# Kernel optimization log

Hardware: AMD Instinct MI355X
Metric: run time of the kernel (lower is better)

Reference implementation:

```python
import functools
import jax, jax.numpy as jnp
from jax import lax
import numpy as np

D_MODEL = 1024
BATCH = 2
SEQ = 16384
DEPTH = 1
DEC_BATCH = 32
DEC_SEQ = 16
PAST_LEN = 2048

CHUNK = 64
N_META = 16
GLA_HEADS = 4
GLA_DK = 128
GLA_DV = 256
GLA_RANK = 16
GLA_TAU = 16.0
GLA_BLOCK = 64
DSA_HEADS = 16
DSA_KV_HEADS = 4
DSA_HEAD_DIM = 64
DSA_GROUP = DSA_HEADS // DSA_KV_HEADS
DSA_SCALE = DSA_HEAD_DIM ** -0.5
IDX_HEADS = 8
IDX_DIM = 64
IDX_W_SCALE = (IDX_HEADS ** -0.5) * (IDX_DIM ** -0.5)
TOPK_MAX = 256
Q_BLOCK = 128
NORM_EPS = 1e-5
ALPHA = (2.0 * DEPTH) ** 0.25
BETA = (8.0 * DEPTH) ** -0.25
GLA_QK = GLA_HEADS * GLA_DK
GLA_V = GLA_HEADS * GLA_DV
DSA_Q = DSA_HEADS * DSA_HEAD_DIM
DSA_KV = DSA_KV_HEADS * DSA_HEAD_DIM
IDX_Q = IDX_HEADS * IDX_DIM
SPLITS = (GLA_QK, GLA_QK, GLA_V, GLA_RANK, GLA_V,
          DSA_Q, DSA_KV, DSA_KV, IDX_Q, IDX_DIM, IDX_HEADS, DSA_Q,
          D_MODEL, D_MODEL)
IN_COLS = sum(SPLITS)
SPLIT_OFFSETS = tuple(int(o) for o in np.cumsum(SPLITS)[:-1])


def layer_norm(x, g, b):
    xf = x.astype(jnp.float32)
    mu = jnp.mean(xf, axis=-1, keepdims=True)
    xc = xf - mu
    var = jnp.mean(xc * xc, axis=-1, keepdims=True)
    return (xc * lax.rsqrt(var + NORM_EPS) * g.astype(jnp.float32) + b.astype(jnp.float32)).astype(x.dtype)


def gla_recurrence(q, k, v, log_f, s0):
    bsz, t = q.shape[0], q.shape[1]
    blk = min(GLA_BLOCK, t)
    nb = -(-t // blk)
    pad = nb * blk - t

    def to_blocks(a):
        a = jnp.pad(a.astype(jnp.float32), ((0, 0), (0, pad), (0, 0), (0, 0)))
        return a.reshape(bsz, nb, blk, a.shape[2], a.shape[3]).transpose(1, 0, 3, 2, 4)

    causal = jnp.tril(jnp.ones((blk, blk), dtype=bool))[:, :, None]

    def step(s, xs):
        qc, kc, vc, gc = xs
        b = jnp.cumsum(gc, axis=2)
        rel = jnp.where(causal, b[:, :, :, None, :] - b[:, :, None, :, :], -jnp.inf)
        a = jnp.einsum('bhid,bhjd,bhijd->bhij', qc, kc, jnp.exp(rel))
        o = (jnp.einsum('bhid,bhde->bhie', qc * jnp.exp(b), s)
             + jnp.einsum('bhij,bhje->bhie', a, vc))
        b_end = b[:, :, -1, :]
        s_new = (jnp.exp(b_end)[..., None] * s
                 + jnp.einsum('bhjd,bhje->bhde', kc * jnp.exp(b_end[:, :, None, :] - b), vc))
        return s_new, o

    s_t, o = lax.scan(step, s0.astype(jnp.float32),
                      (to_blocks(q), to_blocks(k), to_blocks(v), to_blocks(log_f)))
    o = o.transpose(1, 0, 3, 2, 4).reshape(bsz, nb * blk, q.shape[2], v.shape[3])[:, :t]
    return o, s_t


def dsa_select_attend(q, q_i, w_i, adm, k_all, v_all, ki_all, topk):
    bsz, nq = q.shape[0], q.shape[1]
    rel = jax.nn.relu(jnp.einsum('bqhd,bsd->bqhs', q_i.astype(jnp.float32), ki_all.astype(jnp.float32)))
    score = jnp.einsum('bqhs,bqh->bqs', rel, w_i.astype(jnp.float32))
    score = jnp.where(adm[None], score, -jnp.inf)
    top_val, top_idx = lax.top_k(score, topk)
    keep = jnp.isfinite(top_val)
    gather = jax.vmap(lambda rows, idx: rows[idx])
    k_sel = gather(k_all, top_idx)
    v_sel = gather(v_all, top_idx)
    qg = q.reshape(bsz, nq, DSA_KV_HEADS, DSA_GROUP, DSA_HEAD_DIM).astype(jnp.float32)
    logits = jnp.einsum('bqgrd,bqkgd->bqgrk', qg, k_sel.astype(jnp.float32)) * DSA_SCALE
    logits = jnp.where(keep[:, :, None, None, :], logits, -jnp.inf)
    p = jax.nn.softmax(logits, axis=-1)
    o = jnp.einsum('bqgrk,bqkgd->bqgrd', p, v_sel.astype(jnp.float32))
    return o.reshape(bsz, nq, DSA_Q).astype(q.dtype)


def chunk_ids(n):
    pos = jnp.arange(n)
    return jnp.where(pos < N_META, -1, (pos - N_META) // CHUNK)


def prompt_attend(q, q_i, w_i, k, v, k_i):
    bsz, t = q.shape[0], q.shape[1]
    nb = -(-t // Q_BLOCK)
    pad = nb * Q_BLOCK - t
    topk = min(TOPK_MAX, (t - N_META) // 4)
    chunk_k = chunk_ids(t)
    chunk_q = chunk_ids(nb * Q_BLOCK).reshape(nb, Q_BLOCK)

    def blocks(a):
        a = jnp.pad(a, [(0, 0), (0, pad)] + [(0, 0)] * (a.ndim - 2))
        return a.reshape((bsz, nb, Q_BLOCK) + a.shape[2:]).swapaxes(0, 1)

    def one_block(xs):
        qb, qib, wib, cq = xs
        adm = chunk_k[None, :] <= cq[:, None]
        return dsa_select_attend(qb, qib, wib, adm, k, v, k_i, topk)

    o = lax.map(one_block, (blocks(q), blocks(q_i), blocks(w_i), chunk_q))
    return o.swapaxes(0, 1).reshape(bsz, nb * Q_BLOCK, DSA_Q)[:, :t]


def sample_attend(cache_k_l, cache_v_l, cache_ik_l, q, q_i, w_i, k, v, k_i):
    k_all = jnp.concatenate([cache_k_l.astype(k.dtype), k], axis=1)
    v_all = jnp.concatenate([cache_v_l.astype(v.dtype), v], axis=1)
    ki_all = jnp.concatenate([cache_ik_l.astype(k_i.dtype), k_i], axis=1)
    n_keys = k_all.shape[1]
    topk = min(TOPK_MAX, n_keys // 4)
    adm = jnp.ones((q.shape[1], n_keys), dtype=bool)
    return dsa_select_attend(q, q_i, w_i, adm, k_all, v_all, ki_all, topk)


def layer_forward(h, s0, attend, w_in, gla_w2, gla_gate_b, gla_norm_g, idx_kn_g, idx_kn_b,
                  w_gla, w_dsa, gate_b, w_out, ln_g, ln_b):
    bsz, t, _ = h.shape
    (g_q, g_k, g_v, g_low, g_r, d_q, d_k, d_v, i_q, i_k, i_w, d_z, m_a, m_b) = jnp.split(
        h @ w_in, SPLIT_OFFSETS, axis=-1)
    q = (g_q * GLA_DK ** -0.5).reshape(bsz, t, GLA_HEADS, GLA_DK)
    k = g_k.reshape(bsz, t, GLA_HEADS, GLA_DK)
    v = g_v.reshape(bsz, t, GLA_HEADS, GLA_DV)
    log_f = (jax.nn.log_sigmoid((g_low @ gla_w2 + gla_gate_b).astype(jnp.float32)) / GLA_TAU
             ).reshape(bsz, t, GLA_HEADS, GLA_DK)
    o_a, s_t = gla_recurrence(q, k, v, log_f, s0)
    o_a = o_a * lax.rsqrt(jnp.mean(o_a * o_a, axis=-1, keepdims=True) + NORM_EPS) * gla_norm_g.astype(jnp.float32)
    y_a = (o_a.reshape(bsz, t, GLA_V).astype(h.dtype) * jax.nn.silu(g_r)) @ w_gla
    q_d = d_q.reshape(bsz, t, DSA_HEADS, DSA_HEAD_DIM)
    k_d = d_k.reshape(bsz, t, DSA_KV_HEADS, DSA_HEAD_DIM)
    v_d = d_v.reshape(bsz, t, DSA_KV_HEADS, DSA_HEAD_DIM)
    q_i = i_q.reshape(bsz, t, IDX_HEADS, IDX_DIM)
    k_i = layer_norm(i_k, idx_kn_g, idx_kn_b)
    w_i = i_w * IDX_W_SCALE
    o_b = attend(q_d, q_i, w_i, k_d, v_d, k_i)
    y_b = (o_b * jax.nn.silu(d_z)) @ w_dsa
    merged = jax.nn.sigmoid(m_a + gate_b[0]) * y_a + jax.nn.sigmoid(m_b + gate_b[1]) * y_b
    h_new = layer_norm(ALPHA * h + merged @ w_out, ln_g, ln_b)
    return h_new, k_d, v_d, k_i, s_t


def setup_inputs(seed: int = 0) -> dict:
    key = jax.random.key(seed)
    ks = jax.random.split(key, 24)
    n = jax.random.normal
    f32 = jnp.float32
    return {
        'x_prompt': n(ks[0], (BATCH, SEQ, D_MODEL), f32),
        'x_sample': n(ks[1], (DEC_BATCH, DEC_SEQ, D_MODEL), f32),
        'cache_k': n(ks[2], (DEPTH, DEC_BATCH, PAST_LEN, DSA_KV_HEADS, DSA_HEAD_DIM), f32),
        'cache_v': n(ks[3], (DEPTH, DEC_BATCH, PAST_LEN, DSA_KV_HEADS, DSA_HEAD_DIM), f32),
        'cache_idx_k': n(ks[4], (DEPTH, DEC_BATCH, PAST_LEN, IDX_DIM), f32),
        'state_gla': n(ks[5], (DEPTH, DEC_BATCH, GLA_HEADS, GLA_DK, GLA_DV), f32),
        'meta': n(ks[6], (N_META, D_MODEL), f32),
        'ln_in_g': 1.0 + 0.02 * n(ks[7], (D_MODEL,), f32),
        'ln_in_b': 0.02 * n(ks[8], (D_MODEL,), f32),
        'w_in': n(ks[9], (DEPTH, D_MODEL, IN_COLS), f32) * D_MODEL ** -0.5,
        'gla_w2': n(ks[10], (DEPTH, GLA_RANK, GLA_QK), f32) * GLA_RANK ** -0.5,
        'gla_gate_b': 0.1 * n(ks[11], (DEPTH, GLA_QK), f32),
        'gla_norm_g': 1.0 + 0.02 * n(ks[12], (DEPTH, GLA_DV), f32),
        'idx_kn_g': 1.0 + 0.02 * n(ks[13], (DEPTH, IDX_DIM), f32),
        'idx_kn_b': 0.02 * n(ks[14], (DEPTH, IDX_DIM), f32),
        'w_gla': n(ks[15], (DEPTH, GLA_V, D_MODEL), f32) * (GLA_V ** -0.5) * BETA,
        'w_dsa': n(ks[16], (DEPTH, DSA_Q, D_MODEL), f32) * (DSA_Q ** -0.5) * BETA,
        'gate_b': 0.02 * n(ks[17], (DEPTH, 2, D_MODEL), f32),
        'w_out': n(ks[18], (DEPTH, D_MODEL, D_MODEL), f32) * (D_MODEL ** -0.5) * BETA,
        'ln_g': 1.0 + 0.02 * n(ks[19], (DEPTH, D_MODEL), f32),
        'ln_b': 0.02 * n(ks[20], (DEPTH, D_MODEL), f32),
    }


def reference(x_prompt, x_sample, cache_k, cache_v, cache_idx_k, state_gla, meta, ln_in_g, ln_in_b,
              w_in, gla_w2, gla_gate_b, gla_norm_g, idx_kn_g, idx_kn_b, w_gla, w_dsa, gate_b,
              w_out, ln_g, ln_b):
    bsz = x_prompt.shape[0]
    meta_rows = jnp.broadcast_to(meta.astype(x_prompt.dtype)[None], (bsz, N_META, meta.shape[-1]))
    h_p = layer_norm(jnp.concatenate([meta_rows, x_prompt], axis=1), ln_in_g, ln_in_b)
    h_s = layer_norm(x_sample, ln_in_g, ln_in_b)
    s0_p = jnp.zeros((bsz, GLA_HEADS, GLA_DK, GLA_DV), jnp.float32)
    kp, vp, ikp, sp = [], [], [], []
    ksm, vsm, iks, ssm = [], [], [], []
    for l in range(DEPTH):
        weights = (w_in[l], gla_w2[l], gla_gate_b[l], gla_norm_g[l], idx_kn_g[l], idx_kn_b[l],
                   w_gla[l], w_dsa[l], gate_b[l], w_out[l], ln_g[l], ln_b[l])
        h_p, k_l, v_l, ik_l, s_l = layer_forward(h_p, s0_p, prompt_attend, *weights)
        kp.append(k_l); vp.append(v_l); ikp.append(ik_l); sp.append(s_l)
        attend_s = functools.partial(sample_attend, cache_k[l], cache_v[l], cache_idx_k[l])
        h_s, k_l, v_l, ik_l, s_l = layer_forward(h_s, state_gla[l], attend_s, *weights)
        ksm.append(k_l); vsm.append(v_l); iks.append(ik_l); ssm.append(s_l)
    y_prompt = h_p[:, N_META:]
    y_sample = h_s
    k_prompt = jnp.stack(kp, axis=0)
    v_prompt = jnp.stack(vp, axis=0)
    idx_k_prompt = jnp.stack(ikp, axis=0)
    gla_prompt = jnp.stack(sp, axis=0)
    k_sample = jnp.stack(ksm, axis=0)
    v_sample = jnp.stack(vsm, axis=0)
    idx_k_sample = jnp.stack(iks, axis=0)
    gla_sample = jnp.stack(ssm, axis=0)
    return (y_prompt, y_sample, k_prompt, v_prompt, idx_k_prompt, gla_prompt,
            k_sample, v_sample, idx_k_sample, gla_sample)
```

## Files before the change

kernel.hip:

```cpp
#include <hip/hip_runtime.h>
#include <hip/hip_bf16.h>
#include <hip/hip_cooperative_groups.h>
#include <stdint.h>
#include <stdio.h>
namespace cg = cooperative_groups;

typedef unsigned short u16;
typedef uint32_t u32;
typedef __attribute__((ext_vector_type(8))) short bf16x8;
typedef __attribute__((ext_vector_type(4))) short s16x4;
typedef __attribute__((ext_vector_type(4))) float f32x4;
typedef __attribute__((ext_vector_type(16))) float f32x16;
typedef short v4i16_t __attribute__((ext_vector_type(4)));
typedef __attribute__((ext_vector_type(4))) unsigned int u32x4;
typedef __attribute__((address_space(3))) v4i16_t* lds_v4p;

#ifndef ONE_LAUNCH
#define ONE_LAUNCH 1
#endif

#define DM 1024
#define SEQP 16400
#define NPROMPT_ROWS 32800
#define NROWS 33312
#define RPMAX 16912
#define NCOL 8320
#define C_GQ 0
#define C_GK 512
#define C_GV 1024
#define C_GR 2048
#define C_DQ 3072
#define C_DK 4096
#define C_DV 4352
#define C_IQ 4608
#define C_DZ 5120
#define C_MA 6144
#define C_MB 7168
#define C_SM 8192
#define NKEYS_S 2064
#define CAP 576
#define CLIMIT 544
#define CVN 9
#define NORM_EPS 1e-5f
#define ALPHA_F 1.189207115002721f
#define IDX_W_SCALE 0.04419417382415922f
#define GLA_QSCALE 0.08838834764831845f
#define DSA_SCALE 0.125f

struct Params {
  const float *x_prompt, *x_sample, *cache_k, *cache_v, *cache_idx_k, *state_gla, *meta, *ln_in_g, *ln_in_b,
      *w_in, *gla_w2, *gla_gate_b, *gla_norm_g, *idx_kn_g, *idx_kn_b, *w_gla, *w_dsa, *gate_b, *w_out, *ln_g, *ln_b;
  float *y_prompt, *y_sample, *k_prompt, *v_prompt, *idx_k_prompt, *gla_prompt, *k_sample, *v_sample, *idx_k_sample, *gla_sample;
  u16 *WinT, *WglaT, *WdsaT, *WoutT, *H, *P, *KI, *US, *KVS, *KIS, *SEL, *KVP;
  float *STATS, *PS, *DEC;
  unsigned* bar;
};

#define XB_TMO      128
#define XB_XCNT(j)  (256  + 64 * (j))
#define XB_XSUB(j)  (1280 + 64 * (j))
#define XB_XGEN(j)  (2304 + 64 * (j))
#define XB_TOP      3328
#define XB_TOPGEN   3392
#define XCD_BAR_WORDS 3456
#define XB_SPIN_CAP (1u << 22)
#define LAS __attribute__((address_space(3)))
__device__ __forceinline__ unsigned xb_ld(unsigned* p)              { return __hip_atomic_load(p, __ATOMIC_RELAXED, __HIP_MEMORY_SCOPE_AGENT); }
__device__ __forceinline__ unsigned xb_add(unsigned* p, unsigned v) { return __hip_atomic_fetch_add(p, v, __ATOMIC_RELAXED, __HIP_MEMORY_SCOPE_AGENT); }
__device__ __forceinline__ unsigned xb_xcc_id() { return (unsigned)__builtin_amdgcn_s_getreg((3 << 11) | 20) & 0xFu; }
#define XB_SPIN(cond, bar) do { unsigned _sp = 0; while (cond) { __builtin_amdgcn_s_sleep(1); \
    if ((++_sp & 255u) == 0u) { if (xb_ld(&(bar)[XB_TMO])) break; if (_sp > XB_SPIN_CAP) { atomicAdd(&(bar)[XB_TMO], 1u); break; } } } } while (0)
struct XcdBarrier { unsigned* bar; unsigned x; volatile LAS unsigned* st; };
__device__ __forceinline__ XcdBarrier xcd_barrier_post(unsigned* bar, volatile LAS unsigned* st) {
    XcdBarrier b; b.bar = bar; b.x = xb_xcc_id(); b.st = st;
    if (threadIdx.x == 0) (void)xb_add(&bar[XB_XCNT(b.x)], 1u);
    return b;
// ... 31 lines not shown
            __builtin_amdgcn_fence(__ATOMIC_ACQUIRE, "agent");
            xb_add(&bar[XB_XGEN(b.x)], 1u);
            asm volatile("s_waitcnt vmcnt(0)" ::: "memory");
        } else {
            XB_SPIN(xb_ld(&bar[XB_XGEN(b.x)]) == gen, bar);
            __builtin_amdgcn_fence(__ATOMIC_ACQUIRE, "agent");
            asm volatile("s_waitcnt vmcnt(0)" ::: "memory");
        }
    }
    __syncthreads();
}

__device__ __forceinline__ int tid_opaque() { int t = threadIdx.x; asm volatile("" : "+v"(t)); return t; }
#define TIDX tid_opaque()
__device__ __forceinline__ u16 f2bf(float f) {
  u32 u = __float_as_uint(f);
  u += 0x7fffu + ((u >> 16) & 1u);
  return (u16)(u >> 16);
}
__device__ __forceinline__ float bf2f(u16 h) { return __uint_as_float(((u32)h) << 16); }
__device__ __forceinline__ u32 pack2(float a, float b) { return (u32)f2bf(a) | ((u32)f2bf(b) << 16); }
__device__ __forceinline__ float relu1(float x) { float r; asm("v_max_f32 %0, 0, %1" : "=v"(r) : "v"(x)); return r; }
__device__ __forceinline__ u32 cvt_pk_bf16(float lo, float hi) { u32 r; asm("v_cvt_pk_bf16_f32 %0, %1, %2" : "=v"(r) : "v"(lo), "v"(hi)); return r; }
__device__ __forceinline__ float sigmoidf_(float x) { return 1.f / (1.f + __expf(-x)); }
__device__ __forceinline__ float siluf_(float x) { return x / (1.f + __expf(-x)); }

__device__ __forceinline__ float wave_sum(float v) {
#pragma unroll
  for (int o = 32; o > 0; o >>= 1) v += __shfl_xor(v, o);
  return v;
}

__device__ __forceinline__ const float* xrow_ptr(const Params& p, int gr) {
  if (gr < NPROMPT_ROWS) {
    int b = gr / SEQP, pos = gr - b * SEQP;
    return pos < 16 ? p.meta + pos * DM : p.x_prompt + ((size_t)b * 16384 + (pos - 16)) * DM;
  }
  return p.x_sample + (size_t)(gr - NPROMPT_ROWS) * DM;
}
__device__ __forceinline__ float* yrow_ptr(const Params& p, int gr) {
  if (gr < NPROMPT_ROWS) {
    int b = gr / SEQP, pos = gr - b * SEQP;
    return pos < 16 ? nullptr : p.y_prompt + ((size_t)b * 16384 + (pos - 16)) * DM;
  }
  return p.y_sample + (size_t)(gr - NPROMPT_ROWS) * DM;
}
// ... 40 lines not shown
}

__device__ __forceinline__ void phase_prep(const Params& p, char* lds) {
  float* tile = (float*)lds;
  const int nt_in = 130 * 16;
  const int nt_all = nt_in + 3 * 256;
  for (int t = blockIdx.x; t < nt_all; t += gridDim.x) {
    if (t < nt_in) {
      transpose_tile(p.w_in, 8280, p.WinT, (t & 15) * 64, (t >> 4) * 64, true, tile);
    } else {
      int u = t - nt_in, w = u >> 8, r = u & 255;
      const float* s = w == 0 ? p.w_gla : (w == 1 ? p.w_dsa : p.w_out);
      u16* d = w == 0 ? p.WglaT : (w == 1 ? p.WdsaT : p.WoutT);
      transpose_tile(s, DM, d, (r & 15) * 64, (r >> 4) * 64, false, tile);
    }
  }
  const size_t nk4 = (size_t)32 * 2048 * 256 / 4;
  size_t stride = (size_t)gridDim.x * blockDim.x;
  for (size_t i = (size_t)blockIdx.x * blockDim.x + TIDX; i < nk4; i += stride) {
    size_t e = i * 4; size_t row = e >> 8; int c = (int)(e & 255);
    size_t sb = row >> 11, j = row & 2047;
    float4 kv = *(const float4*)(p.cache_k + e);
    float4 vv = *(const float4*)(p.cache_v + e);
    u16* o = p.KVS + (sb * NKEYS_S + j) * 512 + c;
    *(uint2*)o = make_uint2(pack2(kv.x, kv.y), pack2(kv.z, kv.w));
    *(uint2*)(o + 256) = make_uint2(pack2(vv.x, vv.y), pack2(vv.z, vv.w));
  }
  const size_t ni4 = (size_t)32 * 2048 * 64 / 4;
  for (size_t i = (size_t)blockIdx.x * blockDim.x + TIDX; i < ni4; i += stride) {
    size_t e = i * 4; size_t row = e >> 6; int c = (int)(e & 63);
    size_t sb = row >> 11, j = row & 2047;
    float4 kv = *(const float4*)(p.cache_idx_k + e);
    *(uint2*)(p.KIS + (sb * NKEYS_S + j) * 64 + c) = make_uint2(pack2(kv.x, kv.y), pack2(kv.z, kv.w));
  }
}

__device__ __forceinline__ void phase_ln_in(const Params& p, int pass) {
  int R = pass_rows(pass), r0 = pass_row0(pass);
  int wave = TIDX >> 6, lane = TIDX & 63;
  for (int m = blockIdx.x * 4 + wave; m < R; m += gridDim.x * 4) {
    int gr = r0 + m;
    const float* x = xrow_ptr(p, gr);
    float4 v[4];
    float s = 0.f;
#pragma unroll
    for (int i = 0; i < 4; ++i) { v[i] = *(const float4*)(x + i * 256 + lane * 4); s += v[i].x + v[i].y + v[i].z + v[i].w; }
    float mu = wave_sum(s) * (1.f / DM);
    float q = 0.f;
#pragma unroll
// ... 162 lines not shown
  float* glow = (float*)lds;
  int r0g = pass_row0(pass);
  int nblk = pass_nblk(pass);
  int tid = TIDX, lane = tid & 63, wave = tid >> 6;
  for (int tile = blockIdx.x; tile < nblk * 2; tile += gridDim.x) {
    int blk = tile >> 1, hf = tile & 1;
    int row0, len; blk_info(blk, row0, len);
    for (int t = wave; t < (hf == 0 ? len : 0); t += 4) {
      int m = row0 + t, gr = r0g + m;
      float x = p.PS[(size_t)m * 128 + lane];
      float mu = wave_sum(x) * (1.f / 64);
      float xc = x - mu;
      float var = wave_sum(xc * xc) * (1.f / 64);
      float y = xc * rsqrtf(var + NORM_EPS) * p.idx_kn_g[lane] + p.idx_kn_b[lane];
      u16 yb = f2bf(y);
      p.KI[(size_t)m * 64 + lane] = yb;
      if (gr < NPROMPT_ROWS) p.idx_k_prompt[(size_t)gr * 64 + lane] = y;
      else {
        int sr = gr - NPROMPT_ROWS; p.idx_k_sample[(size_t)sr * 64 + lane] = y;
        int sb = sr >> 4, tt = sr & 15;
        p.KIS[((size_t)sb * NKEYS_S + 2048 + tt) * 64 + lane] = yb;
      }
    }
    if (blk < 257 && hf == 0) {
      for (int i = tid; i < len * 64; i += 256) {
        int tt = i >> 6, c = (i & 63) * 8;
        *(uint4*)(p.KVP + (size_t)(row0 + tt) * 512 + c) = *(const uint4*)(p.P + (size_t)(row0 + tt) * NCOL + C_DK + c);
      }
    }
    if (blk >= 257 && hf == 0) {
      int sb = blk - 257;
      for (int i = tid; i < 16 * 512; i += 256) {
        int tt = i >> 9, c = i & 511;
        p.KVS[((size_t)sb * NKEYS_S + 2048 + tt) * 512 + c] = p.P[(size_t)(row0 + tt) * NCOL + C_DK + c];
      }
    }
    for (int i = tid; i < 64 * 16; i += 256) {
      int t = i >> 4, r = i & 15;
      glow[i] = t < len ? p.PS[(size_t)(row0 + t) * 128 + 64 + r] : 0.f;
    }
    __syncthreads();
    {
      const int ch = hf * 256 + tid;
      float w2[16];
#pragma unroll
      for (int r = 0; r < 16; ++r) w2[r] = p.gla_w2[r * 512 + ch];
      float bias = p.gla_gate_b[ch];
      float b = 0.f;
      for (int t = 0; t < len; ++t) {
        float x = bias;
#pragma unroll
        for (int r = 0; r < 16; ++r) x += glow[t * 16 + r] * w2[r];
        float ls = fminf(x, 0.f) - log1pf(expf(-fabsf(x)));
        b += ls * (1.f / 16.f);
        size_t o = (size_t)(row0 + t) * NCOL;
        float qv = bf2f(p.P[o + C_GQ + ch]) * GLA_QSCALE * expf(b);
        float kv = bf2f(p.P[o + C_GK + ch]) * expf(-b);
// ... 429 lines not shown
      for (int hh = 0; hh < 2; ++hh) {
        int sl = rt * 16 + 4 * w + 2 * pp + hh;
        int n = __shfl(cnt[rt][pp], hh * 32);
        if (n > 256) { int nc; u32 nt; compact(cand + sl * CAP, n, 256, nc, nt); n = nc; }
        if (lane == 0) nselp[sl] = n;
      }
#pragma unroll 1
  for (int qq = 0; qq < 8; ++qq) {
    int rt = qq >> 2, qi = qq & 3;
    if ((rt == 0 ? T.nkeys0 : T.nkeys1) == 0) continue;
    int sl = rt * 16 + 4 * w + qi;
    int nsel = nselp[sl];
    const u32* cq = cand + sl * CAP;
    int m = (rt == 0 ? T.qrow0 : T.qrow1) + 4 * w + qi;
    u32 k0 = 4 * lane + 0 < nsel ? 32767u - (cq[4 * lane + 0] & 0x7fffu) : 0u;
    u32 k1 = 4 * lane + 1 < nsel ? 32767u - (cq[4 * lane + 1] & 0x7fffu) : 0u;
    u32 k2 = 4 * lane + 2 < nsel ? 32767u - (cq[4 * lane + 2] & 0x7fffu) : 0u;
    u32 k3 = 4 * lane + 3 < nsel ? 32767u - (cq[4 * lane + 3] & 0x7fffu) : 0u;
    if (!dry) *(uint2*)(p.SEL + (size_t)m * 256 + 4 * lane) = make_uint2(k0 | (k1 << 16), k2 | (k3 << 16));
  }
  __syncthreads();
}

__device__ __forceinline__ void att_unit(const Params& p, int m, int g, int nsel, const u16* __restrict__ kv, int kv_stride,
                                         const u16* sl, u16* vs, bool dry) {
  const int lane = TIDX & 63, g4 = lane >> 4, i16 = lane & 15;
  bf16x8 bq0, bq1;
  {
    bf16x8 z = {0, 0, 0, 0, 0, 0, 0, 0};
    const u16* qp = p.P + (size_t)m * NCOL + C_DQ + (g * 4 + (i16 & 3)) * 64 + g4 * 8;
    bq0 = i16 < 4 ? *(const bf16x8*)(qp) : z;
    bq1 = i16 < 4 ? *(const bf16x8*)(qp + 32) : z;
  }
  const int npad = (nsel + 31) & ~31;
  const int nchunk = (npad + 63) >> 6;
  const u16* kbase = kv + g * 64 + g4 * 8;
  const u16* vbase = kv + 256 + g * 64 + (lane & 7) * 8;
  bf16x8 kc[4][2], kn[4][2];
#pragma unroll
  for (int tt = 0; tt < 4; ++tt) {
    const u16* kp = kbase + (size_t)sl[tt * 16 + i16] * kv_stride;
    kc[tt][0] = *(const bf16x8*)kp; kc[tt][1] = *(const bf16x8*)(kp + 32);
    kn[tt][0] = kc[tt][0]; kn[tt][1] = kc[tt][1];
  }
  float mrun = -3.0e38f, lrun = 0.f;
  f32x4 oacc[4];
#pragma unroll
  for (int dt = 0; dt < 4; ++dt) oacc[dt] = f32x4{0.f, 0.f, 0.f, 0.f};
#pragma unroll 1
  for (int c = 0; c < nchunk; ++c) {
    u32x4 vr[2][4];
#pragma unroll
    for (int s2 = 0; s2 < 2; ++s2)
#pragma unroll
      for (int it = 0; it < 4; ++it)
        vr[s2][it] = *(const u32x4*)(vbase + (size_t)sl[c * 64 + s2 * 32 + it * 8 + (lane >> 3)] * kv_stride);
    if (c + 1 < nchunk) {
#pragma unroll
      for (int tt = 0; tt < 4; ++tt) {
        const u16* kp = kbase + (size_t)sl[(c + 1) * 64 + tt * 16 + i16] * kv_stride;
        kn[tt][0] = *(const bf16x8*)kp; kn[tt][1] = *(const bf16x8*)(kp + 32);
      }
    }
    __builtin_amdgcn_sched_barrier(0);
    f32x4 lg[4];
    float cmax = -3.0e38f;
#pragma unroll
    for (int tt = 0; tt < 4; ++tt) {
      f32x4 cc = {0.f, 0.f, 0.f, 0.f};
      cc = __builtin_amdgcn_mfma_f32_16x16x32_bf16(kc[tt][0], bq0, cc, 0, 0, 0);
      cc = __builtin_amdgcn_mfma_f32_16x16x32_bf16(kc[tt][1], bq1, cc, 0, 0, 0);
#pragma unroll
      for (int r = 0; r < 4; ++r) {
        int ks = (c * 4 + tt) * 16 + 4 * g4 + r;
        float v = ks < nsel ? cc[r] : -3.0e38f;
        lg[tt][r] = v; cmax = fmaxf(cmax, v);
      }
    }
    cmax = fmaxf(cmax, __shfl_xor(cmax, 16)); cmax = fmaxf(cmax, __shfl_xor(cmax, 32));
    float mnew = fmaxf(mrun, cmax);
    float alpha = __expf((mrun - mnew) * DSA_SCALE);
    mrun = mnew;
    bf16x8 pa[2];
    float psum = 0.f;
#pragma unroll
    for (int s2 = 0; s2 < 2; ++s2) {
#pragma unroll
      for (int r = 0; r < 4; ++r) {
        float e0 = __expf((lg[2 * s2][r] - mnew) * DSA_SCALE);
        float e1 = __expf((lg[2 * s2 + 1][r] - mnew) * DSA_SCALE);
        psum += e0 + e1;
        pa[s2][r] = (short)f2bf(e0); pa[s2][4 + r] = (short)f2bf(e1);
      }
    }
    lrun = lrun * alpha + psum;
    float al[4];
#pragma unroll
    for (int r = 0; r < 4; ++r) al[r] = __shfl(alpha, r);
#pragma unroll
    for (int dt = 0; dt < 4; ++dt)
#pragma unroll
      for (int r = 0; r < 4; ++r) oacc[dt][r] *= al[r];
#pragma unroll
    for (int s2 = 0; s2 < 2; ++s2) {
      __builtin_amdgcn_wave_barrier();
#pragma unroll
      for (int it = 0; it < 4; ++it)
        *(u32x4*)(vs + (it * 8 + (lane >> 3)) * 64 + (lane & 7) * 8) = vr[s2][it];
      __builtin_amdgcn_fence(__ATOMIC_RELEASE, "wavefront");
      __builtin_amdgcn_wave_barrier();
      __builtin_amdgcn_fence(__ATOMIC_ACQUIRE, "wavefront");
#pragma unroll
      for (int dt = 0; dt < 4; ++dt) {
        int q = i16 >> 2, pq = i16 & 3;
        const u16* a0 = vs + (4 * g4 + q) * 64 + dt * 16 + 4 * pq;
        const u16* a1 = vs + (16 + 4 * g4 + q) * 64 + dt * 16 + 4 * pq;
        s16x4 lo = __builtin_bit_cast(s16x4, __builtin_amdgcn_ds_read_tr16_b64_v4i16((lds_v4p)(a0)));
        s16x4 hi = __builtin_bit_cast(s16x4, __builtin_amdgcn_ds_read_tr16_b64_v4i16((lds_v4p)(a1)));
        bf16x8 bv = {lo[0], lo[1], lo[2], lo[3], hi[0], hi[1], hi[2], hi[3]};
        oacc[dt] = __builtin_amdgcn_mfma_f32_16x16x32_bf16(pa[s2], bv, oacc[dt], 0, 0, 0);
      }
    }
#pragma unroll
    for (int tt = 0; tt < 4; ++tt) { kc[tt][0] = kn[tt][0]; kc[tt][1] = kn[tt][1]; }
  }
  float sum = lrun;
  sum += __shfl_xor(sum, 16); sum += __shfl_xor(sum, 32);
  float inv[4];
#pragma unroll
  for (int r = 0; r < 4; ++r) inv[r] = 1.f / __shfl(sum, r);
  if (lane < 16 && !dry) {
    size_t o = (size_t)m * NCOL;
#pragma unroll
    for (int r = 0; r < 4; ++r)
#pragma unroll
      for (int dt = 0; dt < 4; ++dt) {
        int col = (g * 4 + r) * 64 + dt * 16 + lane;
        float z = bf2f(p.P[o + C_DZ + col]);
        p.P[o + C_DQ + col] = f2bf(oacc[dt][r] * inv[r] * siluf_(z));
      }
  }
}

__device__ __forceinline__ void phase_att(const Params& p, int pass, char* lds, bool dry, unsigned xcc) {
  const int tid = TIDX, lane = tid & 63, w = tid >> 6;
  u16* sl = (u16*)lds + w * 256;
  u16* vs = (u16*)(lds + 2048) + w * (32 * 64);
  int* item = (int*)(lds + 2048 + 4 * 4096);
  const int ngroups = 1024 + (pass == 1 ? 32 : 0);
  unsigned* ctr = p.bar + XCD_BAR_WORDS + (dry ? 16 : 0) + pass * 4;
  int gsel = (int)(xcc & 3u);
  int tries = 0;
  while (tries < 4) {
    __syncthreads();
    if (tid == 0) *item = (int)atomicAdd(&ctr[gsel], 1u);
    __syncthreads();
    int it = *item;
    if (it >= ngroups) { gsel = (gsel + 1) & 3; ++tries; continue; }
    int row0, nsel; const u16* kv; int kvs;
    if (it < 1024) {
      int c = it >> 2;
      row0 = 16 + 16 * it; int n = 80 + 64 * c; nsel = n < 256 ? n : 256;
      kv = p.KVP; kvs = 512;
    } else {
      int sb = it - 1024;
      row0 = SEQP + 16 * sb; nsel = 256;
      kv = p.KVS + (size_t)sb * NKEYS_S * 512; kvs = 512;
    }
#pragma unroll 1
    for (int qi = 0; qi < 4; ++qi) {
      int m = row0 + 4 * w + qi;
      __builtin_amdgcn_wave_barrier();
      *(uint2*)(sl + 4 * lane) = *(const uint2*)(p.SEL + (size_t)m * 256 + 4 * lane);
      __builtin_amdgcn_fence(__ATOMIC_RELEASE, "wavefront");
      __builtin_amdgcn_wave_barrier();
      __builtin_amdgcn_fence(__ATOMIC_ACQUIRE, "wavefront");
      att_unit(p, m, gsel, nsel, kv, kvs, sl, vs, dry);
    }
  }
}

__device__ __forceinline__ void phase_dsa(const Params& p, int pass, char* lds, bool dry) {
  int ntiles = 512 + (pass == 1 ? 32 : 0);
  for (int t = blockIdx.x; t < ntiles; t += gridDim.x) {
    DTile T;
    if (t < 512) {
      int c = t >> 2, qq = t & 3;
      int chh = 255 - c, cl = c;
      T.qrow0 = 16 + 64 * chh + 16 * qq; T.nkeys0 = 80 + 64 * chh;
      T.qrow1 = 16 + 64 * cl + 16 * qq;  T.nkeys1 = 80 + 64 * cl;
      T.ki = p.KI; T.ki_stride = 64;
      T.kv = p.P + C_DK; T.kv_stride = NCOL;
    } else {
      int sb = t - 512;
      T.qrow0 = SEQP + 16 * sb; T.nkeys0 = NKEYS_S;
      T.qrow1 = SEQP + 16 * sb; T.nkeys1 = 0;
      T.ki = p.KIS + (size_t)sb * NKEYS_S * 64; T.ki_stride = 64;
      T.kv = p.KVS + (size_t)sb * NKEYS_S * 512; T.kv_stride = 512;
    }
    dsa_tile(p, T, lds, dry);
  }
}

template <int BR>
__device__ __forceinline__ void merge_half(const Params& p, int R, int m0, int n0, char* ldsc, bool dry) {
  const int tid = TIDX, lane = tid & 63, w = tid >> 6, wm = w >> 1, wn = w & 1;
  u16* lds = (u16*)ldsc;
  f32x16 acc[2][2];
#pragma unroll
  for (int i = 0; i < 2; ++i)
#pragma unroll
    for (int j = 0; j < 2; ++j)
#pragma unroll
      for (int r = 0; r < 16; ++r) acc[i][j][r] = 0.f;
  gemm_core(p.P + (BR == 0 ? C_GV : C_DQ), NCOL, m0, R, BR == 0 ? p.WglaT : p.WdsaT, DM, n0, DM, acc, lds);
#pragma unroll
  for (int tm = 0; tm < 2; ++tm)
#pragma unroll
    for (int tn = 0; tn < 2; ++tn)
#pragma unroll
      for (int r = 0; r < 16; ++r)
// ... 181 lines not shown
  p.w_dsa = in[16]; p.gate_b = in[17]; p.w_out = in[18]; p.ln_g = in[19]; p.ln_b = in[20];
  float* o = (float*)d_out;
  p.y_prompt = o; o += (size_t)2 * 16384 * 1024;
  p.y_sample = o; o += (size_t)32 * 16 * 1024;
  p.k_prompt = o; o += (size_t)2 * SEQP * 256;
  p.v_prompt = o; o += (size_t)2 * SEQP * 256;
  p.idx_k_prompt = o; o += (size_t)2 * SEQP * 64;
  p.gla_prompt = o; o += (size_t)2 * 131072;
  p.k_sample = o; o += (size_t)512 * 256;
  p.v_sample = o; o += (size_t)512 * 256;
  p.idx_k_sample = o; o += (size_t)512 * 64;
  p.gla_sample = o; o += (size_t)32 * 131072;
  char* wsp = (char*)d_ws;
  size_t off = 0;
  auto take = [&](size_t bytes) { char* r = wsp + off; off = align_up(off + bytes); return r; };
  p.WinT = (u16*)take((size_t)NCOL * DM * 2);
  p.WglaT = (u16*)take((size_t)DM * DM * 2);
  p.WdsaT = (u16*)take((size_t)DM * DM * 2);
  p.WoutT = (u16*)take((size_t)DM * DM * 2);
  p.H = (u16*)take((size_t)RPMAX * DM * 2);
  p.P = (u16*)take((size_t)(RPMAX + 8) * NCOL * 2);
  p.KI = (u16*)take((size_t)RPMAX * 64 * 2);
  p.US = (u16*)take((size_t)289 * 131072 * 2);
  p.KVS = (u16*)take((size_t)32 * NKEYS_S * 512 * 2);
  p.KIS = (u16*)take((size_t)32 * NKEYS_S * 64 * 2);
  p.SEL = (u16*)take((size_t)RPMAX * 256 * 2);
  p.KVP = (u16*)take((size_t)SEQP * 512 * 2);
  p.STATS = (float*)take((size_t)NROWS * 2 * 4);
  p.PS = (float*)take((size_t)RPMAX * 128 * 4);
  p.DEC = (float*)take((size_t)289 * 512 * 4);
  p.bar = (unsigned*)take((size_t)(XCD_BAR_WORDS + 128) * 4);
  if (off > ws_size) { fprintf(stderr, "workspace too small: need %zu have %zu\n", off, ws_size); return; }
#if ONE_LAUNCH
  static int grid_blocks = 0;
  if (!grid_blocks) {
    int dev = 0, cus = 0, per_cu = 0;
    hipGetDevice(&dev);
    hipDeviceGetAttribute(&cus, hipDeviceAttributeMultiprocessorCount, dev);
    hipOccupancyMaxActiveBlocksPerMultiprocessor(&per_cu, fwd_kernel, 256, 0);
    per_cu = 2;
    grid_blocks = cus * per_cu;
  }
  (void)hipMemsetAsync(p.bar, 0, (size_t)(XCD_BAR_WORDS + 128) * 4, stream);
  void* args[] = {&p};
  hipError_t e = hipLaunchCooperativeKernel((void*)fwd_kernel, dim3(grid_blocks), dim3(256), args, 0, stream);
  if (e != hipSuccess) fprintf(stderr, "cooperative launch failed: %s (grid %d)\n", hipGetErrorString(e), grid_blocks);
#else
  (void)hipMemsetAsync(p.bar, 0, (size_t)(XCD_BAR_WORDS + 128) * 4, stream);
  for (int pass = 0; pass < 2; ++pass) {
    phase_kernel<0><<<512, 256, 0, stream>>>(p, pass);
// ... 14 lines not shown
```

Measured before the change: 4.414 ms.

## Store DSA K/V gather buffers in FP8 and pipeline queries per attention item

After: 4.133 ms. 6.4% less time.

```diff
diff --git a/kernel.hip b/kernel.hip
--- a/kernel.hip
+++ b/kernel.hip
@@ -6,6 +6,7 @@
 namespace cg = cooperative_groups;
 
 typedef unsigned short u16;
+typedef unsigned char u8;
 typedef uint32_t u32;
 typedef __attribute__((ext_vector_type(8))) short bf16x8;
 typedef __attribute__((ext_vector_type(4))) short s16x4;
@@ -51,7 +52,8 @@
   const float *x_prompt, *x_sample, *cache_k, *cache_v, *cache_idx_k, *state_gla, *meta, *ln_in_g, *ln_in_b,
       *w_in, *gla_w2, *gla_gate_b, *gla_norm_g, *idx_kn_g, *idx_kn_b, *w_gla, *w_dsa, *gate_b, *w_out, *ln_g, *ln_b;
   float *y_prompt, *y_sample, *k_prompt, *v_prompt, *idx_k_prompt, *gla_prompt, *k_sample, *v_sample, *idx_k_sample, *gla_sample;
-  u16 *WinT, *WglaT, *WdsaT, *WoutT, *H, *P, *KI, *US, *KVS, *KIS, *SEL, *KVP;
+  u16 *WinT, *WglaT, *WdsaT, *WoutT, *H, *P, *KI, *US, *KIS, *SEL;
+  u8 *KV8S, *KV8P;
   float *STATS, *PS, *DEC;
   unsigned* bar;
 };
@@ -129,6 +131,16 @@
 __device__ __forceinline__ u32 pack2(float a, float b) { return (u32)f2bf(a) | ((u32)f2bf(b) << 16); }
 __device__ __forceinline__ float relu1(float x) { float r; asm("v_max_f32 %0, 0, %1" : "=v"(r) : "v"(x)); return r; }
 __device__ __forceinline__ u32 cvt_pk_bf16(float lo, float hi) { u32 r; asm("v_cvt_pk_bf16_f32 %0, %1, %2" : "=v"(r) : "v"(lo), "v"(hi)); return r; }
+__device__ __forceinline__ u32 pk4_fp8(float a, float b, float c, float d) {
+  int r = __builtin_amdgcn_cvt_pk_fp8_f32(a, b, 0, false);
+  r = __builtin_amdgcn_cvt_pk_fp8_f32(c, d, r, true);
+  return (u32)r;
+}
+__device__ __forceinline__ void fp8x4_to_bf16(u32 x, u32& lo, u32& hi) {
+  auto a = __builtin_amdgcn_cvt_pk_f32_fp8((int)x, false);
+  auto b = __builtin_amdgcn_cvt_pk_f32_fp8((int)x, true);
+  lo = cvt_pk_bf16(a[0], a[1]); hi = cvt_pk_bf16(b[0], b[1]);
+}
 __device__ __forceinline__ float sigmoidf_(float x) { return 1.f / (1.f + __expf(-x)); }
 __device__ __forceinline__ float siluf_(float x) { return x / (1.f + __expf(-x)); }
 
@@ -215,9 +227,9 @@
     size_t sb = row >> 11, j = row & 2047;
     float4 kv = *(const float4*)(p.cache_k + e);
     float4 vv = *(const float4*)(p.cache_v + e);
-    u16* o = p.KVS + (sb * NKEYS_S + j) * 512 + c;
-    *(uint2*)o = make_uint2(pack2(kv.x, kv.y), pack2(kv.z, kv.w));
-    *(uint2*)(o + 256) = make_uint2(pack2(vv.x, vv.y), pack2(vv.z, vv.w));
+    u8* o = p.KV8S + (sb * NKEYS_S + j) * 512 + (c >> 6) * 128 + (c & 63);
+    *(u32*)o = pk4_fp8(kv.x, kv.y, kv.z, kv.w);
+    *(u32*)(o + 64) = pk4_fp8(vv.x, vv.y, vv.z, vv.w);
   }
   const size_t ni4 = (size_t)32 * 2048 * 64 / 4;
   for (size_t i = (size_t)blockIdx.x * blockDim.x + TIDX; i < ni4; i += stride) {
@@ -426,17 +438,15 @@
         p.KIS[((size_t)sb * NKEYS_S + 2048 + tt) * 64 + lane] = yb;
       }
     }
-    if (blk < 257 && hf == 0) {
+    if (hf == 0) {
+      u8* dst0 = blk < 257 ? p.KV8P + (size_t)row0 * 512 : p.KV8S + ((size_t)(blk - 257) * NKEYS_S + 2048) * 512;
       for (int i = tid; i < len * 64; i += 256) {
-        int tt = i >> 6, c = (i & 63) * 8;
-        *(uint4*)(p.KVP + (size_t)(row0 + tt) * 512 + c) = *(const uint4*)(p.P + (size_t)(row0 + tt) * NCOL + C_DK + c);
-      }
-    }
-    if (blk >= 257 && hf == 0) {
-      int sb = blk - 257;
-      for (int i = tid; i < 16 * 512; i += 256) {
-        int tt = i >> 9, c = i & 511;
-        p.KVS[((size_t)sb * NKEYS_S + 2048 + tt) * 512 + c] = p.P[(size_t)(row0 + tt) * NCOL + C_DK + c];
+        int tt = i >> 6, c = (i & 63) * 4;
+        const u16* src = p.P + (size_t)(row0 + tt) * NCOL + C_DK + c;
+        uint2 kk = *(const uint2*)src, vv = *(const uint2*)(src + 256);
+        u8* o = dst0 + (size_t)tt * 512 + (c >> 6) * 128 + (c & 63);
+        *(u32*)o = pk4_fp8(bf2f((u16)(kk.x & 0xffff)), bf2f((u16)(kk.x >> 16)), bf2f((u16)(kk.y & 0xffff)), bf2f((u16)(kk.y >> 16)));
+        *(u32*)(o + 64) = pk4_fp8(bf2f((u16)(vv.x & 0xffff)), bf2f((u16)(vv.x >> 16)), bf2f((u16)(vv.y & 0xffff)), bf2f((u16)(vv.y >> 16)));
       }
     }
     for (int i = tid; i < 64 * 16; i += 256) {
@@ -912,7 +922,15 @@
   __syncthreads();
 }
 
-__device__ __forceinline__ void att_unit(const Params& p, int m, int g, int nsel, const u16* __restrict__ kv, int kv_stride,
+typedef __attribute__((ext_vector_type(2))) unsigned int u32x2;
+__device__ __forceinline__ bf16x8 fp8x8_to_bf16x8(u32x2 x) {
+  u32 a0, a1, a2, a3;
+  fp8x4_to_bf16(x[0], a0, a1);
+  fp8x4_to_bf16(x[1], a2, a3);
+  u32x4 r = {a0, a1, a2, a3};
+  return __builtin_bit_cast(bf16x8, r);
+}
+__device__ __forceinline__ void att_unit(const Params& p, int m, int g, int nsel, const u8* __restrict__ kv,
                                          const u16* sl, u16* vs, bool dry) {
   const int lane = TIDX & 63, g4 = lane >> 4, i16 = lane & 15;
   bf16x8 bq0, bq1;
@@ -924,32 +942,39 @@
   }
   const int npad = (nsel + 31) & ~31;
   const int nchunk = (npad + 63) >> 6;
-  const u16* kbase = kv + g * 64 + g4 * 8;
-  const u16* vbase = kv + 256 + g * 64 + (lane & 7) * 8;
-  bf16x8 kc[4][2], kn[4][2];
+  const u8* kbase = kv + g * 128 + g4 * 8;
+  const u8* vbase = kv + g * 128 + 64 + (lane & 3) * 16;
+  u32x2 kc[4][2], kn[4][2];
 #pragma unroll
   for (int tt = 0; tt < 4; ++tt) {
-    const u16* kp = kbase + (size_t)sl[tt * 16 + i16] * kv_stride;
-    kc[tt][0] = *(const bf16x8*)kp; kc[tt][1] = *(const bf16x8*)(kp + 32);
+    const u8* kp = kbase + (size_t)sl[tt * 16 + i16] * 512;
+    kc[tt][0] = *(const u32x2*)kp; kc[tt][1] = *(const u32x2*)(kp + 32);
     kn[tt][0] = kc[tt][0]; kn[tt][1] = kc[tt][1];
   }
+  u32x4 vc[2][2], vn[2][2];
+#pragma unroll
+  for (int s2 = 0; s2 < 2; ++s2)
+#pragma unroll
+    for (int it = 0; it < 2; ++it) {
+      vc[s2][it] = *(const u32x4*)(vbase + (size_t)sl[s2 * 32 + it * 16 + (lane >> 2)] * 512);
+      vn[s2][it] = vc[s2][it];
+    }
   float mrun = -3.0e38f, lrun = 0.f;
   f32x4 oacc[4];
 #pragma unroll
   for (int dt = 0; dt < 4; ++dt) oacc[dt] = f32x4{0.f, 0.f, 0.f, 0.f};
 #pragma unroll 1
   for (int c = 0; c < nchunk; ++c) {
-    u32x4 vr[2][4];
-#pragma unroll
-    for (int s2 = 0; s2 < 2; ++s2)
-#pragma unroll
-      for (int it = 0; it < 4; ++it)
-        vr[s2][it] = *(const u32x4*)(vbase + (size_t)sl[c * 64 + s2 * 32 + it * 8 + (lane >> 3)] * kv_stride);
     if (c + 1 < nchunk) {
 #pragma unroll
+      for (int s2 = 0; s2 < 2; ++s2)
+#pragma unroll
+        for (int it = 0; it < 2; ++it)
+          vn[s2][it] = *(const u32x4*)(vbase + (size_t)sl[(c + 1) * 64 + s2 * 32 + it * 16 + (lane >> 2)] * 512);
+#pragma unroll
       for (int tt = 0; tt < 4; ++tt) {
-        const u16* kp = kbase + (size_t)sl[(c + 1) * 64 + tt * 16 + i16] * kv_stride;
-        kn[tt][0] = *(const bf16x8*)kp; kn[tt][1] = *(const bf16x8*)(kp + 32);
+        const u8* kp = kbase + (size_t)sl[(c + 1) * 64 + tt * 16 + i16] * 512;
+        kn[tt][0] = *(const u32x2*)kp; kn[tt][1] = *(const u32x2*)(kp + 32);
       }
     }
     __builtin_amdgcn_sched_barrier(0);
@@ -958,8 +983,8 @@
 #pragma unroll
     for (int tt = 0; tt < 4; ++tt) {
       f32x4 cc = {0.f, 0.f, 0.f, 0.f};
-      cc = __builtin_amdgcn_mfma_f32_16x16x32_bf16(kc[tt][0], bq0, cc, 0, 0, 0);
-      cc = __builtin_amdgcn_mfma_f32_16x16x32_bf16(kc[tt][1], bq1, cc, 0, 0, 0);
+      cc = __builtin_amdgcn_mfma_f32_16x16x32_bf16(fp8x8_to_bf16x8(kc[tt][0]), bq0, cc, 0, 0, 0);
+      cc = __builtin_amdgcn_mfma_f32_16x16x32_bf16(fp8x8_to_bf16x8(kc[tt][1]), bq1, cc, 0, 0, 0);
 #pragma unroll
       for (int r = 0; r < 4; ++r) {
         int ks = (c * 4 + tt) * 16 + 4 * g4 + r;
@@ -995,8 +1020,14 @@
     for (int s2 = 0; s2 < 2; ++s2) {
       __builtin_amdgcn_wave_barrier();
 #pragma unroll
-      for (int it = 0; it < 4; ++it)
-        *(u32x4*)(vs + (it * 8 + (lane >> 3)) * 64 + (lane & 7) * 8) = vr[s2][it];
+      for (int it = 0; it < 2; ++it) {
+        u32 a0, a1, a2, a3, b0, b1, b2, b3;
+        fp8x4_to_bf16(vc[s2][it][0], a0, a1); fp8x4_to_bf16(vc[s2][it][1], a2, a3);
+        fp8x4_to_bf16(vc[s2][it][2], b0, b1); fp8x4_to_bf16(vc[s2][it][3], b2, b3);
+        u32x4 w0 = {a0, a1, a2, a3}, w1 = {b0, b1, b2, b3};
+        u16* vd = vs + (it * 16 + (lane >> 2)) * 64 + (lane & 3) * 16;
+        *(u32x4*)vd = w0; *(u32x4*)(vd + 8) = w1;
+      }
       __builtin_amdgcn_fence(__ATOMIC_RELEASE, "wavefront");
       __builtin_amdgcn_wave_barrier();
       __builtin_amdgcn_fence(__ATOMIC_ACQUIRE, "wavefront");
@@ -1013,6 +1044,8 @@
     }
 #pragma unroll
     for (int tt = 0; tt < 4; ++tt) { kc[tt][0] = kn[tt][0]; kc[tt][1] = kn[tt][1]; }
+#pragma unroll
+    for (int s2 = 0; s2 < 2; ++s2) { vc[s2][0] = vn[s2][0]; vc[s2][1] = vn[s2][1]; }
   }
   float sum = lrun;
   sum += __shfl_xor(sum, 16); sum += __shfl_xor(sum, 32);
@@ -1032,11 +1065,200 @@
   }
 }
 
+__device__ __forceinline__ void att_item(const Params& p, int m0, int g, int nsel, const u8* __restrict__ kv,
+                                         u16* slw, u16* vs, bool dry) {
+  const int lane = TIDX & 63, g4 = lane >> 4, i16 = lane & 15;
+  const int npad = (nsel + 31) & ~31;
+  const int nchunk = (npad + 63) >> 6;
+  const u8* kbase = kv + g * 128 + g4 * 8;
+  const u8* vbase = kv + g * 128 + 64 + (lane & 3) * 16;
+  const bf16x8 zf = {0, 0, 0, 0, 0, 0, 0, 0};
+  u32x2 selr = *(const u32x2*)(p.SEL + (size_t)m0 * 256 + 4 * lane);
+  __builtin_amdgcn_wave_barrier();
+  *(u32x2*)(slw + 4 * lane) = selr;
+  __builtin_amdgcn_fence(__ATOMIC_RELEASE, "wavefront");
+  __builtin_amdgcn_wave_barrier();
+  __builtin_amdgcn_fence(__ATOMIC_ACQUIRE, "wavefront");
+  selr = *(const u32x2*)(p.SEL + (size_t)(m0 + 1) * 256 + 4 * lane);
+  bf16x8 bq0, bq1, bn0, bn1;
+  {
+    const u16* qp = p.P + (size_t)m0 * NCOL + C_DQ + (g * 4 + (i16 & 3)) * 64 + g4 * 8;
+    bq0 = i16 < 4 ? *(const bf16x8*)(qp) : zf;
+    bq1 = i16 < 4 ? *(const bf16x8*)(qp + 32) : zf;
+    bn0 = bq0; bn1 = bq1;
+  }
+  u32x2 kc[4][2], kn[4][2];
+  u32x4 vc[2][2], vn[2][2];
+#pragma unroll
+  for (int tt = 0; tt < 4; ++tt) {
+    const u8* kp = kbase + (size_t)slw[tt * 16 + i16] * 512;
+    kc[tt][0] = *(const u32x2*)kp; kc[tt][1] = *(const u32x2*)(kp + 32);
+    kn[tt][0] = kc[tt][0]; kn[tt][1] = kc[tt][1];
+  }
+#pragma unroll
+  for (int s2 = 0; s2 < 2; ++s2)
+#pragma unroll
+    for (int it = 0; it < 2; ++it) {
+      vc[s2][it] = *(const u32x4*)(vbase + (size_t)slw[s2 * 32 + it * 16 + (lane >> 2)] * 512);
+      vn[s2][it] = vc[s2][it];
+    }
+  float mrun = -3.0e38f, lrun = 0.f;
+  f32x4 oacc[4];
+#pragma unroll
+  for (int dt = 0; dt < 4; ++dt) oacc[dt] = f32x4{0.f, 0.f, 0.f, 0.f};
+  const int nt = 4 * nchunk;
+  int u = 0, c = 0;
+#pragma unroll 1
+  for (int t = 0; t < nt; ++t) {
+    const int m = m0 + u;
+    if (c + 1 < nchunk) {
+      const u16* slc = slw + (u & 1) * 256 + (c + 1) * 64;
+#pragma unroll
+      for (int s2 = 0; s2 < 2; ++s2)
+#pragma unroll
+        for (int it = 0; it < 2; ++it)
+          vn[s2][it] = *(const u32x4*)(vbase + (size_t)slc[s2 * 32 + it * 16 + (lane >> 2)] * 512);
+#pragma unroll
+      for (int tt = 0; tt < 4; ++tt) {
+        const u8* kp = kbase + (size_t)slc[tt * 16 + i16] * 512;
+        kn[tt][0] = *(const u32x2*)kp; kn[tt][1] = *(const u32x2*)(kp + 32);
+      }
+    } else if (u + 1 < 4) {
+      u16* sln = slw + ((u + 1) & 1) * 256;
+      __builtin_amdgcn_wave_barrier();
+      *(u32x2*)(sln + 4 * lane) = selr;
+      __builtin_amdgcn_fence(__ATOMIC_RELEASE, "wavefront");
+      __builtin_amdgcn_wave_barrier();
+      __builtin_amdgcn_fence(__ATOMIC_ACQUIRE, "wavefront");
+      if (u + 2 < 4) selr = *(const u32x2*)(p.SEL + (size_t)(m + 2) * 256 + 4 * lane);
+#pragma unroll
+      for (int s2 = 0; s2 < 2; ++s2)
+#pragma unroll
+        for (int it = 0; it < 2; ++it)
+          vn[s2][it] = *(const u32x4*)(vbase + (size_t)sln[s2 * 32 + it * 16 + (lane >> 2)] * 512);
+#pragma unroll
+      for (int tt = 0; tt < 4; ++tt) {
+        const u8* kp = kbase + (size_t)sln[tt * 16 + i16] * 512;
+        kn[tt][0] = *(const u32x2*)kp; kn[tt][1] = *(const u32x2*)(kp + 32);
+      }
+      const u16* qp = p.P + (size_t)(m + 1) * NCOL + C_DQ + (g * 4 + (i16 & 3)) * 64 + g4 * 8;
+      bn0 = i16 < 4 ? *(const bf16x8*)(qp) : zf;
+      bn1 = i16 < 4 ? *(const bf16x8*)(qp + 32) : zf;
+    }
+    __builtin_amdgcn_sched_barrier(0);
+    f32x4 lg[4];
+    float cmax = -3.0e38f;
+#pragma unroll
+    for (int tt = 0; tt < 4; ++tt) {
+      f32x4 cc = {0.f, 0.f, 0.f, 0.f};
+      cc = __builtin_amdgcn_mfma_f32_16x16x32_bf16(fp8x8_to_bf16x8(kc[tt][0]), bq0, cc, 0, 0, 0);
+      cc = __builtin_amdgcn_mfma_f32_16x16x32_bf16(fp8x8_to_bf16x8(kc[tt][1]), bq1, cc, 0, 0, 0);
+#pragma unroll
+      for (int r = 0; r < 4; ++r) {
+        int ks = (c * 4 + tt) * 16 + 4 * g4 + r;
+        float v = ks < nsel ? cc[r] : -3.0e38f;
+        lg[tt][r] = v; cmax = fmaxf(cmax, v);
+      }
+    }
+    cmax = fmaxf(cmax, __shfl_xor(cmax, 16)); cmax = fmaxf(cmax, __shfl_xor(cmax, 32));
+    float mnew = fmaxf(mrun, cmax);
+    float alpha = __expf((mrun - mnew) * DSA_SCALE);
+    mrun = mnew;
+    bf16x8 pa[2];
+    float psum = 0.f;
+#pragma unroll
+    for (int s2 = 0; s2 < 2; ++s2) {
+#pragma unroll
+      for (int r = 0; r < 4; ++r) {
+        float e0 = __expf((lg[2 * s2][r] - mnew) * DSA_SCALE);
+        float e1 = __expf((lg[2 * s2 + 1][r] - mnew) * DSA_SCALE);
+        psum += e0 + e1;
+        pa[s2][r] = (short)f2bf(e0); pa[s2][4 + r] = (short)f2bf(e1);
+      }
+    }
+    lrun = lrun * alpha + psum;
+    float al[4];
+#pragma unroll
+    for (int r = 0; r < 4; ++r) al[r] = __shfl(alpha, r);
+#pragma unroll
+    for (int dt = 0; dt < 4; ++dt)
+#pragma unroll
+      for (int r = 0; r < 4; ++r) oacc[dt][r] *= al[r];
+#pragma unroll
+    for (int s2 = 0; s2 < 2; ++s2) {
+      __builtin_amdgcn_wave_barrier();
+#pragma unroll
+      for (int it = 0; it < 2; ++it) {
+        u32 a0, a1, a2, a3, b0, b1, b2, b3;
+        fp8x4_to_bf16(vc[s2][it][0], a0, a1); fp8x4_to_bf16(vc[s2][it][1], a2, a3);
+        fp8x4_to_bf16(vc[s2][it][2], b0, b1); fp8x4_to_bf16(vc[s2][it][3], b2, b3);
+        u32x4 w0 = {a0, a1, a2, a3}, w1 = {b0, b1, b2, b3};
+        u16* vd = vs + (it * 16 + (lane >> 2)) * 64 + (lane & 3) * 16;
+        *(u32x4*)vd = w0; *(u32x4*)(vd + 8) = w1;
+      }
+      __builtin_amdgcn_fence(__ATOMIC_RELEASE, "wavefront");
+      __builtin_amdgcn_wave_barrier();
+      __builtin_amdgcn_fence(__ATOMIC_ACQUIRE, "wavefront");
+#pragma unroll
+      for (int dt = 0; dt < 4; ++dt) {
+        int q = i16 >> 2, pq = i16 & 3;
+        const u16* a0 = vs + (4 * g4 + q) * 64 + dt * 16 + 4 * pq;
+        const u16* a1 = vs + (16 + 4 * g4 + q) * 64 + dt * 16 + 4 * pq;
+        s16x4 lo = __builtin_bit_cast(s16x4, __builtin_amdgcn_ds_read_tr16_b64_v4i16((lds_v4p)(a0)));
+        s16x4 hi = __builtin_bit_cast(s16x4, __builtin_amdgcn_ds_read_tr16_b64_v4i16((lds_v4p)(a1)));
+        bf16x8 bv = {lo[0], lo[1], lo[2], lo[3], hi[0], hi[1], hi[2], hi[3]};
+        oacc[dt] = __builtin_amdgcn_mfma_f32_16x16x32_bf16(pa[s2], bv, oacc[dt], 0, 0, 0);
+      }
+    }
+#pragma unroll
+    for (int tt = 0; tt < 4; ++tt) { kc[tt][0] = kn[tt][0]; kc[tt][1] = kn[tt][1]; }
+#pragma unroll
+    for (int s2 = 0; s2 < 2; ++s2) { vc[s2][0] = vn[s2][0]; vc[s2][1] = vn[s2][1]; }
+    if (c == nchunk - 1) {
+      float sum = lrun;
+      sum += __shfl_xor(sum, 16); sum += __shfl_xor(sum, 32);
+      float inv[4];
+#pragma unroll
+      for (int r = 0; r < 4; ++r) inv[r] = 1.f / __shfl(sum, r);
+      __builtin_amdgcn_wave_barrier();
+      if (lane < 16) {
+#pragma unroll
+        for (int r = 0; r < 4; ++r)
+#pragma unroll
+          for (int dt = 0; dt < 4; ++dt) vs[r * 64 + dt * 16 + lane] = f2bf(oacc[dt][r] * inv[r]);
+      }
+      __builtin_amdgcn_fence(__ATOMIC_RELEASE, "wavefront");
+      __builtin_amdgcn_wave_barrier();
+      __builtin_amdgcn_fence(__ATOMIC_ACQUIRE, "wavefront");
+      if (lane < 32 && !dry) {
+        size_t o = (size_t)m * NCOL + g * 256 + lane * 8;
+        u32x4 ov = *(const u32x4*)(vs + lane * 8);
+        u32x4 zv = *(const u32x4*)(p.P + o + C_DZ);
+        u32x4 rv;
+#pragma unroll
+        for (int k = 0; k < 4; ++k) {
+          float o0 = bf2f((u16)(ov[k] & 0xffff)), o1 = bf2f((u16)(ov[k] >> 16));
+          float z0 = bf2f((u16)(zv[k] & 0xffff)), z1 = bf2f((u16)(zv[k] >> 16));
+          rv[k] = pack2(o0 * siluf_(z0), o1 * siluf_(z1));
+        }
+        *(u32x4*)(p.P + o + C_DQ) = rv;
+      }
+      __builtin_amdgcn_wave_barrier();
+
+      mrun = -3.0e38f; lrun = 0.f;
+#pragma unroll
+      for (int dt = 0; dt < 4; ++dt) oacc[dt] = f32x4{0.f, 0.f, 0.f, 0.f};
+      bq0 = bn0; bq1 = bn1;
+      c = 0; ++u;
+    } else ++c;
+  }
+}
+
 __device__ __forceinline__ void phase_att(const Params& p, int pass, char* lds, bool dry, unsigned xcc) {
   const int tid = TIDX, lane = tid & 63, w = tid >> 6;
-  u16* sl = (u16*)lds + w * 256;
-  u16* vs = (u16*)(lds + 2048) + w * (32 * 64);
-  int* item = (int*)(lds + 2048 + 4 * 4096);
+  u16* sl = (u16*)lds + w * 512;
+  u16* vs = (u16*)(lds + 4096) + w * (32 * 64);
+  int* item = (int*)(lds + 4096 + 4 * 4096);
   const int ngroups = 1024 + (pass == 1 ? 32 : 0);
   unsigned* ctr = p.bar + XCD_BAR_WORDS + (dry ? 16 : 0) + pass * 4;
   int gsel = (int)(xcc & 3u);
@@ -1047,26 +1269,17 @@
     __syncthreads();
     int it = *item;
     if (it >= ngroups) { gsel = (gsel + 1) & 3; ++tries; continue; }
-    int row0, nsel; const u16* kv; int kvs;
+    int row0, nsel; const u8* kv;
     if (it < 1024) {
       int c = it >> 2;
       row0 = 16 + 16 * it; int n = 80 + 64 * c; nsel = n < 256 ? n : 256;
-      kv = p.KVP; kvs = 512;
+      kv = p.KV8P;
     } else {
       int sb = it - 1024;
       row0 = SEQP + 16 * sb; nsel = 256;
-      kv = p.KVS + (size_t)sb * NKEYS_S * 512; kvs = 512;
-    }
-#pragma unroll 1
-    for (int qi = 0; qi < 4; ++qi) {
-      int m = row0 + 4 * w + qi;
-      __builtin_amdgcn_wave_barrier();
-      *(uint2*)(sl + 4 * lane) = *(const uint2*)(p.SEL + (size_t)m * 256 + 4 * lane);
-      __builtin_amdgcn_fence(__ATOMIC_RELEASE, "wavefront");
-      __builtin_amdgcn_wave_barrier();
-      __builtin_amdgcn_fence(__ATOMIC_ACQUIRE, "wavefront");
-      att_unit(p, m, gsel, nsel, kv, kvs, sl, vs, dry);
-    }
+      kv = p.KV8S + (size_t)sb * NKEYS_S * 512;
+    }
+    att_item(p, row0 + 4 * w, gsel, nsel, kv, sl, vs, dry);
   }
 }
 
@@ -1080,13 +1293,13 @@
       T.qrow0 = 16 + 64 * chh + 16 * qq; T.nkeys0 = 80 + 64 * chh;
       T.qrow1 = 16 + 64 * cl + 16 * qq;  T.nkeys1 = 80 + 64 * cl;
       T.ki = p.KI; T.ki_stride = 64;
-      T.kv = p.P + C_DK; T.kv_stride = NCOL;
+      T.kv = nullptr; T.kv_stride = 0;
     } else {
       int sb = t - 512;
       T.qrow0 = SEQP + 16 * sb; T.nkeys0 = NKEYS_S;
       T.qrow1 = SEQP + 16 * sb; T.nkeys1 = 0;
       T.ki = p.KIS + (size_t)sb * NKEYS_S * 64; T.ki_stride = 64;
-      T.kv = p.KVS + (size_t)sb * NKEYS_S * 512; T.kv_stride = 512;
+      T.kv = nullptr; T.kv_stride = 0;
     }
     dsa_tile(p, T, lds, dry);
   }
@@ -1314,10 +1527,10 @@
   p.P = (u16*)take((size_t)(RPMAX + 8) * NCOL * 2);
   p.KI = (u16*)take((size_t)RPMAX * 64 * 2);
   p.US = (u16*)take((size_t)289 * 131072 * 2);
-  p.KVS = (u16*)take((size_t)32 * NKEYS_S * 512 * 2);
+  p.KV8S = (u8*)take((size_t)32 * NKEYS_S * 512);
+  p.KV8P = (u8*)take((size_t)SEQP * 512);
   p.KIS = (u16*)take((size_t)32 * NKEYS_S * 64 * 2);
   p.SEL = (u16*)take((size_t)RPMAX * 256 * 2);
-  p.KVP = (u16*)take((size_t)SEQP * 512 * 2);
   p.STATS = (float*)take((size_t)NROWS * 2 * 4);
   p.PS = (float*)take((size_t)RPMAX * 128 * 4);
   p.DEC = (float*)take((size_t)289 * 512 * 4);
```
